# Kernel tuning notes

Measured on AMD Instinct MI355X. Metric: run time of the kernel, lower is better.

Reference implementation:

```python
"""Interleaved hybrid streaming-encoder trunk, DEPTH layers.

Layer i uses token mixer (i mod 2): 0 -> multi-head latent attention (MLA, DeepSeek-V3
style: low-rank q / kv compression, decoupled rotary key shared by all heads) with a
block-causal chunk mask (CHUNK frames); 1 -> forgetting attention (FoX) with per-head
data-dependent forget gates and strict per-frame causality, no positional encoding.
Every mixer is followed by a dense SwiGLU FFN. Post-norm DeepNorm residuals:
    x <- LayerNorm(alpha * x + sublayer(x)),  alpha = (2*DEPTH)^(1/4).

Inputs:  x (BATCH, SEQ, D_MODEL) float32, positions (BATCH, SEQ) int32 (absolute stream
         positions used by the MLA rotary key), plus per-layer parameters stacked over
         the layers that use them.
Output:  (BATCH, SEQ, D_MODEL).
"""
import jax, jax.numpy as jnp
from jax import lax

D_MODEL = 2048
BATCH = 4
SEQ = 4096
DEPTH = 2

CHUNK = 64
Q_BLOCK = 128
N_MIXERS = 2
N_MLA_LAYERS = (DEPTH + 1) // 2
N_FOX_LAYERS = DEPTH // 2

MLA_HEADS = 16
MLA_NOPE_DIM = 128
MLA_ROPE_DIM = 64
MLA_V_DIM = 128
MLA_Q_RANK = 512
MLA_KV_RANK = 512
MLA_IN_DIM = MLA_Q_RANK + MLA_KV_RANK + MLA_ROPE_DIM
ROPE_THETA = 10000.0

FOX_HEADS = 16
FOX_HEAD_DIM = 128
FOX_WIDTH = FOX_HEADS * FOX_HEAD_DIM

FFN_HIDDEN = -(-(8 * D_MODEL) // (3 * 256)) * 256

DEEPNORM_ALPHA = float((2 * DEPTH) ** 0.25)
DEEPNORM_BETA = float((8 * DEPTH) ** -0.25)
LN_EPS = 1e-5
RMS_EPS = 1e-6
NEG_INF = -1e30


def layer_norm(x, g, b):
    xf = x.astype(jnp.float32)
    mu = jnp.mean(xf, axis=-1, keepdims=True)
    var = jnp.mean(jnp.square(xf - mu), axis=-1, keepdims=True)
    y = (xf - mu) * lax.rsqrt(var + LN_EPS)
    return (y * g.astype(jnp.float32) + b.astype(jnp.float32)).astype(x.dtype)


def rms_norm(x, g):
    xf = x.astype(jnp.float32)
    y = xf * lax.rsqrt(jnp.mean(jnp.square(xf), axis=-1, keepdims=True) + RMS_EPS)
    return (y * g.astype(jnp.float32)).astype(x.dtype)


def rope_tables(positions, dim):
    inv_freq = ROPE_THETA ** (-jnp.arange(0, dim, 2, dtype=jnp.float32) / dim)
    ang = positions.astype(jnp.float32)[..., None] * inv_freq
    return jnp.cos(ang), jnp.sin(ang)


def apply_rope(t, cos, sin):
    half = t.shape[-1] // 2
    t1 = t[..., :half].astype(jnp.float32)
    t2 = t[..., half:].astype(jnp.float32)
    out = jnp.concatenate([t1 * cos - t2 * sin, t2 * cos + t1 * sin], axis=-1)
    return out.astype(t.dtype)


def to_blocks(t):
    b, s = t.shape[0], t.shape[1]
    return jnp.moveaxis(t.reshape(b, s // Q_BLOCK, Q_BLOCK, *t.shape[2:]), 1, 0)


def from_blocks(t):
    n, b = t.shape[0], t.shape[1]
    return jnp.moveaxis(t, 0, 1).reshape(b, n * Q_BLOCK, *t.shape[3:])


def mla_mixer(x, cos, sin, w_in, q_norm_g, w_q_up, kv_norm_g, w_kv_up, w_o):
    b, s, _ = x.shape
    h = jnp.einsum('bsd,de->bse', x, w_in)
    c_q = h[..., :MLA_Q_RANK]
    c_kv = h[..., MLA_Q_RANK:MLA_Q_RANK + MLA_KV_RANK]
    k_rope = h[..., MLA_Q_RANK + MLA_KV_RANK:]
    q = jnp.einsum('bsr,re->bse', rms_norm(c_q, q_norm_g), w_q_up)
    q = q.reshape(b, s, MLA_HEADS, MLA_NOPE_DIM + MLA_ROPE_DIM)
    q_nope = q[..., :MLA_NOPE_DIM]
    q_rope = apply_rope(q[..., MLA_NOPE_DIM:], cos[:, :, None, :], sin[:, :, None, :])
    k_rope = apply_rope(k_rope, cos, sin)
    kv = jnp.einsum('bsr,re->bse', rms_norm(c_kv, kv_norm_g), w_kv_up)
    kv = kv.reshape(b, s, MLA_HEADS, MLA_NOPE_DIM + MLA_V_DIM)
    k_nope = kv[..., :MLA_NOPE_DIM]
    v = kv[..., MLA_NOPE_DIM:]
    scale = (MLA_NOPE_DIM + MLA_ROPE_DIM) ** -0.5
    k_chunk = jnp.arange(s) // CHUNK

    def block(args):
        i, qn, qr = args
        sc = (jnp.einsum('bqhn,bkhn->bhqk', qn, k_nope)
              + jnp.einsum('bqhr,bkr->bhqk', qr, k_rope)).astype(jnp.float32) * scale
        q_chunk = (i * Q_BLOCK + jnp.arange(Q_BLOCK)) // CHUNK
        allowed = k_chunk[None, :] <= q_chunk[:, None]
        sc = jnp.where(allowed, sc, NEG_INF)
        p = jax.nn.softmax(sc, axis=-1).astype(v.dtype)
        return jnp.einsum('bhqk,bkhv->bqhv', p, v)

    n_blk = s // Q_BLOCK
    o = lax.map(block, (jnp.arange(n_blk), to_blocks(q_nope), to_blocks(q_rope)))
    o = from_blocks(o).reshape(b, s, MLA_HEADS * MLA_V_DIM)
    return jnp.einsum('bse,ed->bsd', o, w_o)


def fox_mixer(x, w_in, b_f, w_o):
    b, s, _ = x.shape
    h = jnp.einsum('bsd,de->bse', x, w_in)
    q = h[..., :FOX_WIDTH].reshape(b, s, FOX_HEADS, FOX_HEAD_DIM)
    k = h[..., FOX_WIDTH:2 * FOX_WIDTH].reshape(b, s, FOX_HEADS, FOX_HEAD_DIM)
    v = h[..., 2 * FOX_WIDTH:3 * FOX_WIDTH].reshape(b, s, FOX_HEADS, FOX_HEAD_DIM)
    f_logit = h[..., 3 * FOX_WIDTH:].astype(jnp.float32) + b_f.astype(jnp.float32)
    log_f = jax.nn.log_sigmoid(f_logit)
    c = jnp.cumsum(log_f, axis=1)
    c_k = jnp.transpose(c, (0, 2, 1))
    scale = FOX_HEAD_DIM ** -0.5
    k_pos = jnp.arange(s)

    def block(args):
        i, qb, cb = args
        sc = jnp.einsum('bqhd,bkhd->bhqk', qb, k).astype(jnp.float32) * scale
        sc = sc + jnp.transpose(cb, (0, 2, 1))[..., None] - c_k[:, :, None, :]
        q_pos = i * Q_BLOCK + jnp.arange(Q_BLOCK)
        sc = jnp.where(k_pos[None, :] <= q_pos[:, None], sc, NEG_INF)
        p = jax.nn.softmax(sc, axis=-1).astype(v.dtype)
        return jnp.einsum('bhqk,bkhd->bqhd', p, v)

    n_blk = s // Q_BLOCK
    o = lax.map(block, (jnp.arange(n_blk), to_blocks(q), to_blocks(c)))
    o = from_blocks(o).reshape(b, s, FOX_WIDTH)
    return jnp.einsum('bse,ed->bsd', o, w_o)


def swiglu_ffn(x, w_gu, w_down):
    gu = jnp.einsum('bsd,df->bsf', x, w_gu)
    g, u = gu[..., :FFN_HIDDEN], gu[..., FFN_HIDDEN:]
    return jnp.einsum('bsf,fd->bsd', jax.nn.silu(g) * u, w_down)


def _dense(key, shape, fan_in, scale=1.0):
    return jax.random.normal(key, shape, jnp.float32) * (scale * fan_in ** -0.5)


def setup_inputs(seed: int = 0) -> dict:
    key = jax.random.key(seed)
    ks = jax.random.split(key, 24)
    NA, NF, L, D = N_MLA_LAYERS, N_FOX_LAYERS, DEPTH, D_MODEL
    beta = DEEPNORM_BETA
    x = jax.random.normal(ks[0], (BATCH, SEQ, D), jnp.float32)
    offset = jax.random.randint(ks[1], (BATCH, 1), 0, 1024, dtype=jnp.int32) * CHUNK
    positions = (offset + jnp.arange(SEQ, dtype=jnp.int32)[None, :]).astype(jnp.int32)

    mla_w_in = _dense(ks[2], (NA, D, MLA_IN_DIM), D)
    mla_q_norm_g = 1.0 + 0.02 * jax.random.normal(ks[3], (NA, MLA_Q_RANK), jnp.float32)
    mla_w_q_up = _dense(ks[4], (NA, MLA_Q_RANK, MLA_HEADS * (MLA_NOPE_DIM + MLA_ROPE_DIM)), MLA_Q_RANK)
    mla_kv_norm_g = 1.0 + 0.02 * jax.random.normal(ks[5], (NA, MLA_KV_RANK), jnp.float32)
    wk = _dense(ks[6], (NA, MLA_KV_RANK, MLA_HEADS, MLA_NOPE_DIM), MLA_KV_RANK)
    wv = _dense(ks[7], (NA, MLA_KV_RANK, MLA_HEADS, MLA_V_DIM), MLA_KV_RANK, beta)
    mla_w_kv_up = jnp.concatenate([wk, wv], axis=-1).reshape(
        NA, MLA_KV_RANK, MLA_HEADS * (MLA_NOPE_DIM + MLA_V_DIM))
    mla_w_o = _dense(ks[8], (NA, MLA_HEADS * MLA_V_DIM, D), MLA_HEADS * MLA_V_DIM, beta)

    fq = _dense(ks[9], (NF, D, FOX_WIDTH), D)
    fk = _dense(ks[10], (NF, D, FOX_WIDTH), D)
    fv = _dense(ks[11], (NF, D, FOX_WIDTH), D, beta)
    ff = _dense(ks[12], (NF, D, FOX_HEADS), D, 0.1)
    fox_w_in = jnp.concatenate([fq, fk, fv, ff], axis=-1)
    fox_b_f = 4.0 + 0.5 * jax.random.normal(ks[13], (NF, FOX_HEADS), jnp.float32)
    fox_w_o = _dense(ks[14], (NF, FOX_WIDTH, D), FOX_WIDTH, beta)

    ffn_w_gu = _dense(ks[15], (L, D, 2 * FFN_HIDDEN), D, beta)
    ffn_w_down = _dense(ks[16], (L, FFN_HIDDEN, D), FFN_HIDDEN, beta)
    ln_mix_g = 1.0 + 0.02 * jax.random.normal(ks[17], (L, D), jnp.float32)
    ln_mix_b = 0.02 * jax.random.normal(ks[18], (L, D), jnp.float32)
    ln_ffn_g = 1.0 + 0.02 * jax.random.normal(ks[19], (L, D), jnp.float32)
    ln_ffn_b = 0.02 * jax.random.normal(ks[20], (L, D), jnp.float32)
    return {
        "x": x, "positions": positions,
        "mla_w_in": mla_w_in, "mla_q_norm_g": mla_q_norm_g, "mla_w_q_up": mla_w_q_up,
        "mla_kv_norm_g": mla_kv_norm_g, "mla_w_kv_up": mla_w_kv_up, "mla_w_o": mla_w_o,
        "fox_w_in": fox_w_in, "fox_b_f": fox_b_f, "fox_w_o": fox_w_o,
        "ffn_w_gu": ffn_w_gu, "ffn_w_down": ffn_w_down,
        "ln_mix_g": ln_mix_g, "ln_mix_b": ln_mix_b, "ln_ffn_g": ln_ffn_g, "ln_ffn_b": ln_ffn_b,
    }


def reference(x, positions, mla_w_in, mla_q_norm_g, mla_w_q_up, mla_kv_norm_g, mla_w_kv_up,
              mla_w_o, fox_w_in, fox_b_f, fox_w_o, ffn_w_gu, ffn_w_down,
              ln_mix_g, ln_mix_b, ln_ffn_g, ln_ffn_b):
    cos, sin = rope_tables(positions, MLA_ROPE_DIM)
    for i in range(DEPTH):
        j = i // N_MIXERS
        if i % N_MIXERS == 0:
            mix = mla_mixer(x, cos, sin, mla_w_in[j], mla_q_norm_g[j], mla_w_q_up[j],
                            mla_kv_norm_g[j], mla_w_kv_up[j], mla_w_o[j])
        else:
            mix = fox_mixer(x, fox_w_in[j], fox_b_f[j], fox_w_o[j])
        x = layer_norm(DEEPNORM_ALPHA * x + mix, ln_mix_g[i], ln_mix_b[i])
        x = layer_norm(DEEPNORM_ALPHA * x + swiglu_ffn(x, ffn_w_gu[i], ffn_w_down[i]),
                       ln_ffn_g[i], ln_ffn_b[i])
    return x
```

## Files before the change

kernel.hip:

```cpp
#include <hip/hip_runtime.h>
#include <hip/hip_cooperative_groups.h>
#include <hip/hip_bf16.h>
#include <cstdio>
#include <cstdint>
namespace cg = cooperative_groups;
#ifndef ONE_LAUNCH
#define ONE_LAUNCH 1
#endif
__device__ __forceinline__ int lane_opaque() { int l; asm volatile("v_mbcnt_lo_u32_b32 %0, -1, 0\n\tv_mbcnt_hi_u32_b32 %0, -1, %0" : "=v"(l)); return l; }
#define LAS __attribute__((address_space(3)))
#define XB_TMO      128
#define XB_XCNT(j)  (256  + 64 * (j))
#define XB_XSUB(j)  (1280 + 64 * (j))
#define XB_XGEN(j)  (2304 + 64 * (j))
#define XB_TOP      3328
#define XB_TOPGEN   3392
#define XCD_BAR_WORDS 3456
#define XB_SPIN_CAP (1u << 18)

__device__ __forceinline__ unsigned xb_ld(unsigned* p)              { return __hip_atomic_load(p, __ATOMIC_RELAXED, __HIP_MEMORY_SCOPE_AGENT); }
__device__ __forceinline__ unsigned xb_add(unsigned* p, unsigned v) { return __hip_atomic_fetch_add(p, v, __ATOMIC_RELAXED, __HIP_MEMORY_SCOPE_AGENT); }
__device__ __forceinline__ unsigned xb_xcc_id() { return (unsigned)__builtin_amdgcn_s_getreg((3 << 11) | 20) & 0xFu; }
#define XB_SPIN(cond, bar) do { unsigned _sp = 0; while (cond) { __builtin_amdgcn_s_sleep(1); \
    if ((++_sp & 255u) == 0u) { if (xb_ld(&(bar)[XB_TMO])) break; if (_sp > XB_SPIN_CAP) { atomicAdd(&(bar)[XB_TMO], 1u); break; } } } } while (0)
// ... 376 lines not shown
        if (wr == 1) PG8_BAR;
        PG8_WAIT_V(4); PG8_BAR;
        PG8_STAGE(PG8_SB(1, 0), cB + kstep, voffB); PG8_STAGE(PG8_SA(1, 0), cA + kstep, voffA); PG8_STAGE(PG8_SB(1, 1), cB + hstep + kstep, voffB);
        PG8_WAIT_V(6); PG8_BAR;
    }
    for (;;) {
        const bool has_next = S.next(ui + 1, nxt);
        const char* nA = has_next ? (const char*)g.A + (size_t)nxt.pm * tstep : cA; const char* nB = has_next ? (const char*)g.Bt + (size_t)nxt.pn * tstep : cB;
        for (int t = 0; t < nt; t += 2) {
            const bool last = (t == nt - 2);
            const char* a1 = cA + (size_t)(t + 1) * kstep;
            const char* a2 = last ? nA : cA + (size_t)(t + 2) * kstep; const char* b2 = last ? nB : cB + (size_t)(t + 2) * kstep;
            const char* a3 = a2 + kstep; const char* b3 = b2 + kstep;
            if (last && has_next) S.a_ready(nxt);
            if constexpr (SP2) {
            PG8_LDB(B0, 0, 0); PG8_LDB(B1, 0, 1); PG8_SCHED; PG8_LDA(At, 0, 0); PG8_STAGE(PG8_SA(1, 1), a1 + hstep, voffA);
            PG8_WAIT_V(8); PG8_WAIT_L(0); PG8_BAR; PG8_MMA(0, 0, At, B0); PG8_MMA(0, 1, At, B1); PG8_BAR; PG8_SCHED;
            PG8_LDA(At, 0, 1); PG8_STAGE(PG8_SB(0, 0), b2, voffB); PG8_STAGE(PG8_SB(0, 1), b2 + hstep, voffB); PG8_STAGE(PG8_SA(0, 0), a2, voffA);
            PG8_WAIT_V(8); PG8_WAIT_L(0); PG8_BAR; PG8_MMA(1, 0, At, B0); PG8_MMA(1, 1, At, B1); PG8_BAR; PG8_SCHED;
            PG8_LDB(B0, 1, 0); PG8_LDB(B1, 1, 1); PG8_SCHED; PG8_LDA(At, 1, 0); PG8_STAGE(PG8_SA(0, 1), a2 + hstep, voffA);
            PG8_WAIT_V(8); PG8_WAIT_L(0); PG8_BAR; PG8_MMA(0, 0, At, B0); PG8_MMA(0, 1, At, B1); PG8_BAR; PG8_SCHED;
            PG8_LDA(At, 1, 1); PG8_STAGE(PG8_SB(1, 0), b3, voffB); PG8_STAGE(PG8_SB(1, 1), b3 + hstep, voffB); PG8_STAGE(PG8_SA(1, 0), a3, voffA);
            PG8_WAIT_V(8); PG8_WAIT_L(0); PG8_BAR; PG8_MMA(1, 0, At, B0); PG8_MMA(1, 1, At, B1); PG8_BAR; PG8_SCHED;
            } else {
            PG8_LDB(B0, 0, 0); PG8_SCHED; PG8_LDA(At, 0, 0); PG8_STAGE(PG8_SA(1, 1), a1 + hstep, voffA);
            PG8_WAIT_L(8); PG8_BAR; PG8_WAIT_L(0); PG8_MMA(0, 0, At, B0); PG8_BAR; PG8_SCHED;
            PG8_LDB(B1, 0, 1); PG8_STAGE(PG8_SB(0, 0), b2, voffB);
            PG8_BAR; PG8_WAIT_L(0); PG8_MMA(0, 1, At, B1); PG8_BAR;
            PG8_LDA(At, 0, 1); PG8_STAGE(PG8_SA(0, 0), a2, voffA);
            PG8_BAR; PG8_WAIT_L(0); PG8_MMA(1, 0, At, B0); PG8_BAR; PG8_SCHED;
            PG8_STAGE(PG8_SB(0, 1), b2 + hstep, voffB);
            PG8_WAIT_V(6); PG8_BAR; PG8_MMA(1, 1, At, B1); PG8_BAR;
            PG8_LDB(B0, 1, 0); PG8_SCHED; PG8_LDA(At, 1, 0); PG8_STAGE(PG8_SA(0, 1), a2 + hstep, voffA);
            PG8_WAIT_L(8); PG8_BAR; PG8_WAIT_L(0); PG8_MMA(0, 0, At, B0); PG8_BAR; PG8_SCHED;
            PG8_LDB(B1, 1, 1); PG8_STAGE(PG8_SB(1, 0), b3, voffB);
            PG8_BAR; PG8_WAIT_L(0); PG8_MMA(0, 1, At, B1); PG8_BAR;
            PG8_LDA(At, 1, 1); PG8_STAGE(PG8_SA(1, 0), a3, voffA);
            PG8_BAR; PG8_WAIT_L(0); PG8_MMA(1, 0, At, B0); PG8_BAR; PG8_SCHED;
            PG8_STAGE(PG8_SB(1, 1), b3 + hstep, voffB);
            PG8_WAIT_V(6); PG8_BAR; PG8_MMA(1, 1, At, B1); PG8_BAR;
            }
        }
        if constexpr (ALIGN_EPI) { if (wr == 0) PG8_BAR; }
        if constexpr (!Epi::AFTER_DRAIN) { E(acc, cur, wr, wc, fr, fq);
#ifdef XEPI2
            for (int q_ = 0; q_ < XEPI2; ++q_) { asm volatile("" ::: "memory"); E(acc, cur, wr, wc, fr, fq); }
#endif
            S.done(cur); }
        if (!has_next) break;
#pragma unroll
        for (int a = 0; a < 2; ++a)
#pragma unroll
            for (int b = 0; b < 2; ++b)
#pragma unroll
                for (int m = 0; m < 4; ++m)
#pragma unroll
                    for (int n = 0; n < 2; ++n) acc[a][b][m][n] = (f32x4){0.f, 0.f, 0.f, 0.f};
        cur = nxt; cA = nA; cB = nB; ++ui;
        if constexpr (ALIGN_EPI) { if (wr == 1) PG8_BAR; }
    }
    PG8_WAIT_V(0);
    if constexpr (!ALIGN_EPI) { if (wr == 0) PG8_BAR; }
    PG8_BAR;
    if constexpr (Epi::AFTER_DRAIN) { E.fused(acc, cur, wr, wc, fr, fq, lds, wid, lane); S.done(cur); }
#undef PG8_SA
#undef PG8_SB
#undef PG8_STAGE
#undef PG8_LDA
#undef PG8_LDB
#undef PG8_MMA
#undef PG8_WAIT_V
#undef PG8_WAIT_L
#undef PG8_BAR
#undef PG8_SCHED
}
}
namespace att {
using bf16 = __hip_bfloat16;
typedef short bf16x8 __attribute__((ext_vector_type(8)));
typedef short s16x4 __attribute__((ext_vector_type(4)));
typedef float f32x16 __attribute__((ext_vector_type(16)));
typedef float f32x4 __attribute__((ext_vector_type(4)));
typedef unsigned u32x4 __attribute__((ext_vector_type(4)));
template <class A, class Bt> struct same_t { static constexpr bool v = false; };
template <class A> struct same_t<A, A> { static constexpr bool v = true; };

#define KSWZ(row, colB) ((row) * 256 + ((colB) ^ (((row) & 7) << 4)))
#define SBAR() __builtin_amdgcn_sched_barrier(0)
__device__ __forceinline__ int v_st(int k, int c) { const int kk = (k & ~0xC) | ((k & 4) << 1) | ((k & 8) >> 1); return ((kk >> 3) * 4 + (c >> 5)) * 512 + ((kk & 7) * 32 + (c & 31)) * 2; }
__device__ __forceinline__ int v_rd_base(int lane) { return ((lane & 3) << 3) | (((lane >> 2) & 3) << 6) | (((lane >> 4) & 1) << 5) | (((lane >> 5) & 1) << 8); }
constexpr int v_rd_off(int d0, int ks, int half) { return d0 * 512 + ks * 4096 + half * 2048; }
__device__ __forceinline__ int crow(int r, int hi) { return (r & 3) + 8 * (r >> 2) + 4 * hi; }
__device__ __forceinline__ unsigned cvtpk(float lo, float hi) {
    unsigned r; asm volatile("v_cvt_pk_bf16_f32 %0, %1, %2" : "=v"(r) : "v"(lo), "v"(hi)); return r;
}
__device__ __forceinline__ bf16x8 pack8(f32x4 a, f32x4 b) {
    u32x4 w = {cvtpk(a[0], a[1]), cvtpk(a[2], a[3]), cvtpk(b[0], b[1]), cvtpk(b[2], b[3])};
    return *reinterpret_cast<bf16x8*>(&w);
}
template <class T> __device__ __forceinline__ bf16x8 load8(const T* p) {
    if constexpr (same_t<T, float>::v) { return pack8(*(const f32x4*)p, *(const f32x4*)(p + 4)); }
    else { return *reinterpret_cast<const bf16x8*>(p); }
}
__device__ __forceinline__ void mask_tile(f32x16& p0, f32x16& p1, int dq, unsigned W) {
    const float NEG = -__builtin_inff();
#pragma unroll
    for (int r = 0; r < 16; ++r) {
        const int c = (r & 3) + 8 * (r >> 2);
        if ((unsigned)(dq - c) >= W) p0[r] = NEG;
        if ((unsigned)(dq - c - 32) >= W) p1[r] = NEG;
    }
}
constexpr int SHM_V = 16384;
template <int DQK> struct ACfg { static constexpr float SCALE = DQK == 192 ? 0.07216878364870323f : 0.08838834764831845f; };
constexpr float THR = 8.f;
template <int DQK>
__device__ __forceinline__ void partialSM(f32x16& p0, f32x16& p1, float& m_reg, float& mn, float& alpha) {
    constexpr float SCALE = ACfg<DQK>::SCALE;
    float pmax = p0[0]; for (int r = 1; r < 16; ++r) pmax = fmaxf(pmax, p0[r]); for (int r = 0; r < 16; ++r) pmax = fmaxf(pmax, p1[r]);
    { auto rr = __builtin_amdgcn_permlane32_swap(__float_as_uint(pmax), __float_as_uint(pmax), false, false);
      pmax = fmaxf(__uint_as_float(rr[0]), __uint_as_float(rr[1])); }
    constexpr float C2 = 1.4426950408889634f * SCALE;
    if (__builtin_expect(__all((pmax - m_reg) * SCALE <= THR), 1)) { mn = m_reg; alpha = 1.f; }
    else { mn = fmaxf(m_reg, pmax); alpha = __builtin_amdgcn_exp2f((m_reg - mn) * C2); m_reg = mn; }
    const float mnL = -mn * C2;
    for (int r = 0; r < 16; ++r) p0[r] = fmaf(p0[r], C2, mnL); for (int r = 0; r < 16; ++r) p1[r] = fmaf(p1[r], C2, mnL);
    for (int r = 0; r < 16; ++r) p0[r] = __builtin_amdgcn_exp2f(p0[r]);
}
template <int DQK, bool FOX>
__device__ __forceinline__ void qkt(f32x16& p0, f32x16& p1, const char* kl, const float* cb  , int r32, int hi, const bf16x8* qr) {
    if constexpr (FOX) {
#pragma unroll
        for (int i = 0; i < 4; ++i) { const f32x4 a = *(const f32x4*)(cb + 8 * i), b = *(const f32x4*)(cb + 32 + 8 * i);
            p0[4 * i] = a[0]; p0[4 * i + 1] = a[1]; p0[4 * i + 2] = a[2]; p0[4 * i + 3] = a[3];
            p1[4 * i] = b[0]; p1[4 * i + 1] = b[1]; p1[4 * i + 2] = b[2]; p1[4 * i + 3] = b[3]; }
    } else { p0 = f32x16{}; p1 = f32x16{}; }
    const char* krow = kl + r32 * 256; const int x16 = (r32 & 15) << 4;
#pragma unroll
    for (int d0 = 0; d0 < 8; ++d0) { const char* a = krow + (((d0 * 2 + hi) << 4) ^ x16);
        bf16x8 b0 = *reinterpret_cast<const bf16x8*>(a);
        bf16x8 b1 = *reinterpret_cast<const bf16x8*>(a + 32 * 256);
        p0 = __builtin_amdgcn_mfma_f32_32x32x16_bf16(b0, qr[d0], p0, 0, 0, 0);
        p1 = __builtin_amdgcn_mfma_f32_32x32x16_bf16(b1, qr[d0], p1, 0, 0, 0); }
    if constexpr (DQK == 192) {
        const char* rrow = kl + 16384 + r32 * 128; const int x8 = ((r32 >> 1) & 7) << 4;
#pragma unroll
        for (int d0 = 0; d0 < 4; ++d0) { const char* a = rrow + (((d0 * 2 + hi) << 4) ^ x8);
            bf16x8 b0 = *reinterpret_cast<const bf16x8*>(a);
            bf16x8 b1 = *reinterpret_cast<const bf16x8*>(a + 32 * 128);
            p0 = __builtin_amdgcn_mfma_f32_32x32x16_bf16(b0, qr[8 + d0], p0, 0, 0, 0);
            p1 = __builtin_amdgcn_mfma_f32_32x32x16_bf16(b1, qr[8 + d0], p1, 0, 0, 0); }
    }
}
__device__ __forceinline__ void finishSM(f32x16& p0, f32x16& p1, float alpha, float& l_reg, bf16x8& pa0, bf16x8& pa1, bf16x8& pa2, bf16x8& pa3) {
    for (int r = 0; r < 16; ++r) p1[r] = __builtin_amdgcn_exp2f(p1[r]);
    float ps = 0; for (int r = 0; r < 16; ++r) ps += p0[r]; for (int r = 0; r < 16; ++r) ps += p1[r];
    { auto rr = __builtin_amdgcn_permlane32_swap(__float_as_uint(ps), __float_as_uint(ps), false, false);
      ps = __uint_as_float(rr[0]) + __uint_as_float(rr[1]); }
    l_reg = l_reg * alpha + ps;
#define PK4(P, B_, OUT) do { unsigned a0 = cvtpk(P[B_+0], P[B_+1]), a1 = cvtpk(P[B_+2], P[B_+3]);                          \
        unsigned b0 = cvtpk(P[B_+4], P[B_+5]), b1 = cvtpk(P[B_+6], P[B_+7]);                                             \
        auto r0 = __builtin_amdgcn_permlane32_swap(a0, b0, false, false); auto r1 = __builtin_amdgcn_permlane32_swap(a1, b1, false, false); \
        u32x4 w = {r0[0], r1[0], r0[1], r1[1]}; OUT = *reinterpret_cast<bf16x8*>(&w); } while (0)
    PK4(p0, 0, pa0); PK4(p0, 8, pa1); PK4(p1, 0, pa2); PK4(p1, 8, pa3);
#undef PK4
}
__device__ __forceinline__ void pv_tile(f32x16* o, int vb0  , bf16x8 pa0, bf16x8 pa1, bf16x8 pa2, bf16x8 pa3) {
#define TRRD(dst, off) asm volatile("ds_read_b64_tr_b16 %0, %1 offset:%2" : "=&v"(dst) : "v"(vb0), "i"(off) : "memory")
#define PV_RD(L, H, ks) do { constexpr int b_ = (ks) * 4096; TRRD(L[0], b_); TRRD(H[0], b_ + 2048); TRRD(L[1], b_ + 512); TRRD(H[1], b_ + 512 + 2048); \
        TRRD(L[2], b_ + 1024); TRRD(H[2], b_ + 1024 + 2048); TRRD(L[3], b_ + 1536); TRRD(H[3], b_ + 1536 + 2048); } while (0)
#define PV_MM(L, H, pa) do { _Pragma("unroll") for (int d0 = 0; d0 < 4; ++d0) \
        o[d0] = __builtin_amdgcn_mfma_f32_32x32x16_bf16(pa, (bf16x8){L[d0][0], L[d0][1], L[d0][2], L[d0][3], H[d0][0], H[d0][1], H[d0][2], H[d0][3]}, o[d0], 0, 0, 0); } while (0)
#define PV_WAIT(n) do { asm volatile("s_waitcnt lgkmcnt(" #n ")" ::: "memory"); SBAR(); } while (0)
    s16x4 la[4], ha[4], lb[4], hb[4];
    PV_RD(la, ha, 0); PV_RD(lb, hb, 1);
    PV_WAIT(8); PV_MM(la, ha, pa0); SBAR();
    PV_RD(la, ha, 2);
    PV_WAIT(8); PV_MM(lb, hb, pa1); SBAR();
    PV_RD(lb, hb, 3);
    PV_WAIT(8); PV_MM(la, ha, pa2); SBAR();
    PV_WAIT(0); PV_MM(lb, hb, pa3);
#undef PV_RD
#undef PV_MM
#undef PV_WAIT
#undef TRRD
}
constexpr int SEQ = 4096, NHEAD = 16, TOKP = 2048;
template <int DQK, bool FOX>
__device__ __forceinline__ void attn_phase(char* lds, LAS unsigned char* ldsl, const bf16* __restrict__ Q, const bf16* __restrict__ Kn, const bf16* __restrict__ Kr, const bf16* __restrict__ V,
                                           bf16* __restrict__ O, const float* __restrict__ logf, int G, int bid, const int wid) {
    constexpr int QP = NHEAD * DQK;
    constexpr int SLOT = DQK == 192 ? 40960 : 32768;
    constexpr int VOFF = DQK == 192 ? 24576 : 16384;
    const int lane = lane_opaque(), tid = wid * 64 + lane, r32 = lane & 31, hi = lane >> 5;
    float* wsb = (float*)(lds + 3 * SLOT); float* ws = wsb + wid * 64; float* li_l = ws; float* al_l = ws + 32;
    float* Cb = wsb + 8 * 64;
    float* scn = Cb + 4096;
    unsigned koff0, koff1, voff0, voff1, roff;
    { const int q0 = wid * 128 + lane, q1 = q0 + 64;
      { const int row = q0 >> 4, src = (q0 & 15) ^ (row & 15); koff0 = (unsigned)(row * TOKP + src * 8) * 2u; }
      { const int row = q1 >> 4, src = (q1 & 15) ^ (row & 15); koff1 = (unsigned)(row * TOKP + src * 8) * 2u; }
      { const int s = q0 >> 5, w = q0 & 31, kk = (s >> 2) * 8 + (w >> 2), c = (s & 3) * 32 + (w & 3) * 8, k = (kk & ~0xC) | ((kk & 4) << 1) | ((kk & 8) >> 1); voff0 = (unsigned)(k * TOKP + c) * 2u; }
      { const int s = q1 >> 5, w = q1 & 31, kk = (s >> 2) * 8 + (w >> 2), c = (s & 3) * 32 + (w & 3) * 8, k = (kk & ~0xC) | ((kk & 4) << 1) | ((kk & 8) >> 1); voff1 = (unsigned)(k * TOKP + c) * 2u; }
      { const int q = wid * 64 + lane, row = q >> 3, src = (q & 7) ^ ((row >> 1) & 7); roff = (unsigned)(row * 64 + src * 8) * 2u; } }
    const int vrd = (int)(uintptr_t)lds + VOFF + v_rd_base(lane);
#define A_GLDS(gp_, lp_) __builtin_amdgcn_global_load_lds((const unsigned*)(gp_), (LAS unsigned*)(lp_), 16, 0, 0)
#define A_DMA(kb_, slot_) do { LAS unsigned char* d_ = ldsl + (slot_) * SLOT + wid * 2048; const char* kg_ = (const char*)(Kh + (size_t)(kb_) * TOKP); const char* vg_ = (const char*)(Vh + (size_t)(kb_) * TOKP); \
        A_GLDS(kg_ + koff0, d_); A_GLDS(kg_ + koff1, d_ + 1024);                                                        \
        if constexpr (DQK == 192) A_GLDS((const char*)(Krh + (size_t)(kb_) * 64) + roff, ldsl + (slot_) * SLOT + 16384 + wid * 1024); \
        A_GLDS(vg_ + voff0, d_ + VOFF); A_GLDS(vg_ + voff1, d_ + VOFF + 1024); } while (0)
#define A_BAR() do { asm volatile("s_waitcnt lgkmcnt(0)" ::: "memory"); __builtin_amdgcn_s_barrier(); asm volatile("" ::: "memory"); } while (0)
#define A_VMW(n) do { if constexpr (DQK == 192) { if ((n) == 1) asm volatile("s_waitcnt vmcnt(5)" ::: "memory"); else asm volatile("s_waitcnt vmcnt(0)" ::: "memory"); } \
                      else { if ((n) == 1) asm volatile("s_waitcnt vmcnt(4)" ::: "memory"); else asm volatile("s_waitcnt vmcnt(0)" ::: "memory"); } } while (0)
    for (int L = bid; L < 512; L += G) {
        const int xcd = L & 7, idx = L >> 3, bh = xcd + 8 * (idx >> 3), x = idx & 7, b = bh >> 4, h = bh & 15;
        const size_t row0 = (size_t)b * SEQ;
        const bf16* Kh = Kn + row0 * TOKP + h * 128; const bf16* Vh = V + row0 * TOKP + h * 128; const bf16* Krh = Kr + row0 * 64;
        for (int pass = 0; pass < 2; ++pass) {
            const int qb = pass ? 15 - x : x, P0 = qb * 256, NT = P0 / 64 + 4;
            __syncthreads();
            A_DMA(0, 0); A_DMA(64, 1);
            if constexpr (FOX) {
                float v[8]; float s = 0.f; const int k0 = tid * 8; const bool on = k0 < P0 + 256;
#pragma unroll
                for (int j = 0; j < 8; ++j) { v[j] = on ? logf[(row0 + k0 + j) * 16 + h] : 0.f; }
#pragma unroll
                for (int j = 0; j < 8; ++j) { s += v[j]; v[j] = s; }
                float inc = s;
#pragma unroll
                for (int o_ = 1; o_ < 64; o_ <<= 1) { const float t_ = __shfl_up(inc, o_); if (lane >= o_) inc += t_; }
                if (lane == 63) scn[wid] = inc;
                __syncthreads();
                float base = inc - s;
                for (int w_ = 0; w_ < wid; ++w_) base += scn[w_];
                if (on) {
#pragma unroll
                    for (int j = 0; j < 8; ++j) Cb[k0 + j] = -(base + v[j]) * 11.313708498984761f;
                }
            }
            bf16x8 qr[DQK / 16];
            { int qoff = r32 * QP + hi * 8; asm volatile("" : "+v"(qoff));
              const bf16* qp = Q + (row0 + P0 + wid * 32) * QP + h * DQK + qoff;
#pragma unroll
              for (int d0 = 0; d0 < DQK / 16; ++d0) qr[d0] = *reinterpret_cast<const bf16x8*>(qp + d0 * 16); }
            asm volatile("s_waitcnt vmcnt(0)" ::: "memory");
#pragma unroll
            for (int d0 = 0; d0 < DQK / 16; ++d0) asm volatile("" : "+v"(qr[d0]));
            A_BAR();
            const int qlo = P0 + wid * 32, qloE = FOX ? qlo : (qlo | 63), qhiE = FOX ? qlo + 31 : (qlo | 63), qm = (FOX ? (qlo + r32) : ((qlo + r32) | 63)) - 4 * hi;
            float m_reg = -1e30f, l_reg = 0.f; f32x16 o[4] = {};
            f32x16 p0, p1; float mn, alpha; bf16x8 pa0, pa1, pa2, pa3;
#define A_RESC(a) do { if (__any((a) < 1.f)) { if (hi == 0) al_l[r32] = (a); asm volatile("s_waitcnt lgkmcnt(0)" ::: "memory");              \
                     for (int d_ = 0; d_ < 4; ++d_) for (int r = 0; r < 16; ++r) o[d_][r] *= al_l[crow(r, hi)]; } } while (0)
            int sc = 0, s2 = 2;
#pragma unroll 1
            for (int t = 0; t < NT; ++t) { const int kb_ = t * 64; const int kn_ = (t + 2 < NT ? t + 2 : NT - 1) * 64;
                const bool act_ = kb_ <= qhiE;
                if (act_) { SBAR(); qkt<DQK, FOX>(p0, p1, lds + sc * SLOT, Cb + kb_ + 4 * hi, r32, hi, qr); SBAR(); }
                A_DMA(kn_, s2);
                SBAR();
                if (act_) { if (kb_ + 63 > qloE) mask_tile(p0, p1, qm - kb_, 1u << 30);
                    partialSM<DQK>(p0, p1, m_reg, mn, alpha); finishSM(p0, p1, alpha, l_reg, pa0, pa1, pa2, pa3);
                    A_RESC(alpha); SBAR();
                    pv_tile(o, vrd + sc * SLOT, pa0, pa1, pa2, pa3); SBAR(); }
                A_VMW(1);
                A_BAR();
                sc = sc == 2 ? 0 : sc + 1; s2 = s2 == 2 ? 0 : s2 + 1; }
            A_VMW(0);
            if (hi == 0) li_l[r32] = l_reg; asm volatile("s_waitcnt lgkmcnt(0)" ::: "memory");
            bf16* Ow = O + (row0 + P0 + wid * 32) * TOKP + h * 128;
            int obase = hi * 4 * TOKP + r32; asm volatile("" : "+v"(obase));
#pragma unroll
            for (int r = 0; r < 16; ++r) { const int orow = (r & 3) + 8 * (r >> 2); const float rl = __builtin_amdgcn_rcpf(li_l[orow + 4 * hi]);
#pragma unroll
                for (int d0 = 0; d0 < 4; ++d0) { const float v = o[d0][r] * rl; const float vn = __shfl_xor(v, 1);
                    if ((r32 & 1) == 0) *(unsigned*)(Ow + obase + orow * TOKP + d0 * 32) = cvtpk(v, vn); } }
#undef A_RESC
        }
    }
#undef A_GLDS
#undef A_DMA
#undef A_BAR
#undef A_VMW
}
#undef SBAR
}
typedef unsigned short bf16_t;
typedef float f32x4 __attribute__((ext_vector_type(4)));
typedef unsigned u32x4 __attribute__((ext_vector_type(4)));
typedef unsigned u32x2 __attribute__((ext_vector_type(2)));
constexpr int M = 16384, DM = 2048, FFH = 5632, NPH = 17;
constexpr float ALPHA = 1.4142135623730951f;
constexpr size_t MiB = 1u << 20;
constexpr size_t WS_WIN0 = 1 * MiB, WS_WQUP = 6 * MiB, WS_WKVUP = 9 * MiB, WS_WO0 = 13 * MiB, WS_WIN1 = 21 * MiB, WS_WO1 = 46 * MiB,
                 WS_WGU0 = 54 * MiB, WS_WGU1 = 98 * MiB, WS_WDN0 = 142 * MiB, WS_WDN1 = 164 * MiB, WS_TAB = 186 * MiB, WS_LOGF = 190 * MiB,
                 WS_PART = 191 * MiB, WS_XB = 192 * MiB, WS_R = 256 * MiB;
constexpr size_t WS_Q = WS_R, WS_H0 = WS_R, WS_K = WS_R + 96 * MiB, WS_V = WS_R + 160 * MiB, WS_O = WS_R + 224 * MiB, WS_CQN = WS_R + 288 * MiB, WS_CKVN = WS_R + 304 * MiB, WS_KROPE = WS_R + 320 * MiB;
constexpr size_t WS_FQ = WS_R, WS_FK = WS_R + 64 * MiB, WS_FV = WS_R + 128 * MiB, WS_HFF = WS_R;
constexpr int LDS_BYTES = 147456;
#ifndef GALIGN
#define GALIGN true
#endif
#ifndef GSP2
#define GSP2 true
#endif

__device__ __forceinline__ unsigned cvtpk2(float lo, float hi) { unsigned r; asm volatile("v_cvt_pk_bf16_f32 %0, %1, %2" : "=v"(r) : "v"(lo), "v"(hi)); return r; }
__device__ __forceinline__ float wave_sum(float v) {
#pragma unroll
    for (int o = 1; o < 64; o <<= 1) v += __shfl_xor(v, o);
    return v;
}
__device__ __forceinline__ void transpose_item(const float* __restrict__ W, int K, int nsrc, int ndst, bf16_t* __restrict__ WT, LAS unsigned char* scr, int item, int lane, int kind) {
    const int nblk = ndst / 64, kb = item / nblk, nb = item - kb * nblk, k0 = 128 * kb, n0 = 64 * nb;
    int src0 = n0; bool ropeblk = false;
    if (kind == 2) { const int t = n0 >> 8, bj = (n0 >> 7) & 1, j = n0 & 127; src0 = bj * FFH + t * 128 + j; }
    if (kind == 1) ropeblk = (n0 % 192) == 128;
    const int nn = (lane & 15) * 4, kp = lane >> 4; const bool valid = src0 + nn < nsrc;
    int pr[4];
#pragma unroll
    for (int e = 0; e < 4; ++e) { const int j = nn + e; pr[e] = (ropeblk ? (j < 32 ? 2 * j : 2 * (j - 32) + 1) : j) * 272 + kp * 4; }
    const float* wp = W + (size_t)(k0 + 2 * kp) * nsrc + src0 + nn;
#pragma unroll
    for (int h = 0; h < 2; ++h) { f32x4 va[8], vb[8];
#pragma unroll
        for (int i = 0; i < 8; ++i) { va[i] = (f32x4){0.f, 0.f, 0.f, 0.f}; vb[i] = va[i];
            if (valid) { const float* p = wp + (size_t)(8 * (8 * h + i)) * nsrc; va[i] = *(const f32x4*)p; vb[i] = *(const f32x4*)(p + nsrc); } }
#pragma unroll
        for (int i = 0; i < 8; ++i) { const int ko = (8 * h + i) * 16;
            *(LAS unsigned*)(scr + pr[0] + ko) = cvtpk2(va[i][0], vb[i][0]); *(LAS unsigned*)(scr + pr[1] + ko) = cvtpk2(va[i][1], vb[i][1]);
            *(LAS unsigned*)(scr + pr[2] + ko) = cvtpk2(va[i][2], vb[i][2]); *(LAS unsigned*)(scr + pr[3] + ko) = cvtpk2(va[i][3], vb[i][3]); } }
    asm volatile("s_waitcnt lgkmcnt(0)" ::: "memory");
#pragma unroll
    for (int j = 0; j < 16; ++j) { const int q = j * 64 + lane, row = q >> 4, c = q & 15;
        const u32x4 o = *(const LAS u32x4*)(scr + row * 272 + c * 16);
        *(u32x4*)(WT + (size_t)(n0 + row) * K + k0 + 8 * c) = o; }
    asm volatile("s_waitcnt lgkmcnt(0)" ::: "memory");
}
__device__ const float INV_FREQ[32] = {1.0f, 0.7498942017555237f, 0.5623413324356079f, 0.4216965138912201f, 0.3162277638912201f, 0.23713737726211548f, 0.17782793939113617f, 0.1333521455526352f, 0.10000000149011612f, 0.0749894231557846f, 0.05623413249850273f, 0.04216964915394783f, 0.03162277489900589f, 0.023713737726211548f, 0.017782794311642647f, 0.013335213996469975f, 0.009999999776482582f, 0.007498942315578461f, 0.005623413249850273f, 0.0042169648222625256f, 0.003162277629598975f, 0.0023713738191872835f, 0.0017782794311642647f, 0.0013335214462131262f, 0.0010000000474974513f, 0.0007498941849917173f, 0.000562341301701963f, 0.0004216965171508491f, 0.0003162277571391314f, 0.00023713737027719617f, 0.00017782794020604342f, 0.0001333521504420787f};

struct Args { const float* in[17]; const int* pos; float* out; unsigned char* ws; int ph_lo, ph_hi; };

__device__ __forceinline__ void phase_prep(const Args& a, unsigned char* ws, LAS unsigned char* ldsl, int bid, int G, int tid, int wid, int lane) {
    LAS unsigned char* scr = ldsl + wid * 17408;
    const int gw = bid * 8 + wid, NGW = G * 8;
    constexpr int I0 = 16 * 20, I1 = 4 * 48, I2 = 4 * 64, I3 = 16 * 32, I4 = 16 * 97, I5 = 16 * 32, I6 = 16 * 176, I8 = 44 * 32;
    constexpr int NIT = I0 + I1 + I2 + I3 + I4 + I5 + 2 * I6 + 2 * I8;
    for (int it = gw; it < NIT; it += NGW) {
        int r = it;
        if (r < I6) { transpose_item(a.in[11], 2048, 11264, 11264, (bf16_t*)(ws + WS_WGU0), scr, r, lane, 2); continue; } r -= I6;
        if (r < I6) { transpose_item(a.in[11] + (size_t)2048 * 11264, 2048, 11264, 11264, (bf16_t*)(ws + WS_WGU1), scr, r, lane, 2); continue; } r -= I6;
        if (r < I8) { transpose_item(a.in[12], 5632, 2048, 2048, (bf16_t*)(ws + WS_WDN0), scr, r, lane, 0); continue; } r -= I8;
        if (r < I8) { transpose_item(a.in[12] + (size_t)5632 * 2048, 5632, 2048, 2048, (bf16_t*)(ws + WS_WDN1), scr, r, lane, 0); continue; } r -= I8;
        if (r < I4) { transpose_item(a.in[8], 2048, 6160, 6208, (bf16_t*)(ws + WS_WIN1), scr, r, lane, 0); continue; } r -= I4;
        if (r < I0) { transpose_item(a.in[2], 2048, 1088, 1280, (bf16_t*)(ws + WS_WIN0), scr, r, lane, 0); continue; } r -= I0;
        if (r < I1) { transpose_item(a.in[4], 512, 3072, 3072, (bf16_t*)(ws + WS_WQUP), scr, r, lane, 1); continue; } r -= I1;
        if (r < I2) { transpose_item(a.in[6], 512, 4096, 4096, (bf16_t*)(ws + WS_WKVUP), scr, r, lane, 0); continue; } r -= I2;
        if (r < I3) { transpose_item(a.in[7], 2048, 2048, 2048, (bf16_t*)(ws + WS_WO0), scr, r, lane, 0); continue; } r -= I3;
        transpose_item(a.in[10], 2048, 2048, 2048, (bf16_t*)(ws + WS_WO1), scr, r, lane, 0);
    }
    { const f32x4* x4 = (const f32x4*)a.in[0]; u32x4* o = (u32x4*)(ws + WS_XB); const size_t n8 = (size_t)M * DM / 8;
      const size_t stride = (size_t)G * 512;
      for (size_t i = (size_t)bid * 512 + tid; i < n8; i += 4 * stride) { f32x4 v0[4], v1[4];
#pragma unroll
          for (int u = 0; u < 4; ++u) { const size_t j = i + u * stride; if (j < n8) { v0[u] = x4[2 * j]; v1[u] = x4[2 * j + 1]; } }
#pragma unroll
          for (int u = 0; u < 4; ++u) { const size_t j = i + u * stride; if (j < n8) { u32x4 w; w.x = cvtpk2(v0[u][0], v0[u][1]); w.y = cvtpk2(v0[u][2], v0[u][3]); w.z = cvtpk2(v1[u][0], v1[u][1]); w.w = cvtpk2(v1[u][2], v1[u][3]); o[j] = w; } } } }
    { float* tab = (float*)(ws + WS_TAB);
      for (int i = bid * 512 + tid; i < M * 32; i += G * 512) { const int row = i >> 5, j = i & 31;
          const float ang = (float)a.pos[row] * INV_FREQ[j]; const double ad = (double)ang;
          const double kq = __builtin_rint(ad * 0.15915494309189535); const float rf = (float)__builtin_fma(-kq, 6.283185307179586, ad);
          tab[2 * (size_t)i] = cosf(rf); tab[2 * (size_t)i + 1] = sinf(rf); } }
}
__device__ __forceinline__ void phase_ln(float* XR, bf16_t* xb, const float* __restrict__ g, const float* __restrict__ bta, int bid, int G, int wid, int lane) {
    const int gw = bid * 8 + wid, NGW = G * 8;
    for (int row = gw; row < M; row += NGW) {
        f32x4* xr = (f32x4*)(XR + (size_t)row * DM) + lane; f32x4 v[8]; float s = 0.f;
#pragma unroll
        for (int j = 0; j < 8; ++j) { v[j] = xr[64 * j]; s += (v[j][0] + v[j][1]) + (v[j][2] + v[j][3]); }
        const float mean = wave_sum(s) * (1.f / DM); float s2 = 0.f;
#pragma unroll
        for (int j = 0; j < 8; ++j) { v[j] = v[j] - mean; s2 += (v[j][0] * v[j][0] + v[j][1] * v[j][1]) + (v[j][2] * v[j][2] + v[j][3] * v[j][3]); }
        const float rstd = 1.0f / sqrtf(wave_sum(s2) * (1.f / DM) + 1e-5f);
        u32x2* ob = (u32x2*)(xb + (size_t)row * DM) + lane;
#pragma unroll
        for (int j = 0; j < 8; ++j) { const f32x4 gg = ((const f32x4*)g)[lane + 64 * j], bb = ((const f32x4*)bta)[lane + 64 * j]; const f32x4 y = v[j] * rstd * gg + bb;
            xr[64 * j] = y; u32x2 w; w.x = cvtpk2(y[0], y[1]); w.y = cvtpk2(y[2], y[3]); ob[64 * j] = w; }
    }
}
__device__ __forceinline__ void phase_mla_norm(const float* __restrict__ h0, bf16_t* cqn, bf16_t* ckvn, bf16_t* krope, const float* __restrict__ gq, const float* __restrict__ gkv, const float* __restrict__ tab,
                                               int bid, int G, int wid, int lane) {
    const int gw = bid * 8 + wid, NGW = G * 8;
    for (int row = gw; row < M; row += NGW) {
        const float* hr = h0 + (size_t)row * 1280;
#pragma unroll
        for (int part = 0; part < 2; ++part) {
            const f32x4 a0 = *(const f32x4*)(hr + part * 512 + lane * 8), a1 = *(const f32x4*)(hr + part * 512 + lane * 8 + 4);
            float ss = (a0[0] * a0[0] + a0[1] * a0[1]) + (a0[2] * a0[2] + a0[3] * a0[3]) + (a1[0] * a1[0] + a1[1] * a1[1]) + (a1[2] * a1[2] + a1[3] * a1[3]);
            const float rstd = 1.0f / sqrtf(wave_sum(ss) * (1.f / 512.f) + 1e-6f);
            const float* gp = (part ? gkv : gq) + lane * 8; const f32x4 g0 = *(const f32x4*)gp, g1 = *(const f32x4*)(gp + 4);
            const f32x4 y0 = a0 * rstd * g0, y1 = a1 * rstd * g1;
            u32x4 w; w.x = cvtpk2(y0[0], y0[1]); w.y = cvtpk2(y0[2], y0[3]); w.z = cvtpk2(y1[0], y1[1]); w.w = cvtpk2(y1[2], y1[3]);
            *(u32x4*)((part ? ckvn : cqn) + (size_t)row * 512 + lane * 8) = w;
        }
        if (lane < 32) { const float t1 = hr[1024 + lane], t2 = hr[1024 + 32 + lane]; const float c = tab[((size_t)row * 32 + lane) * 2], s = tab[((size_t)row * 32 + lane) * 2 + 1];
            *(unsigned*)(krope + (size_t)row * 64 + 2 * lane) = cvtpk2(t1 * c - t2 * s, t2 * c + t1 * s); }
    }
}

__global__ void __launch_bounds__(512) mega_fwd(Args a) {
    extern __shared__ __attribute__((aligned(16))) unsigned char lds[];
    cg::grid_group grid = cg::this_grid();
    const int wid = __builtin_amdgcn_readfirstlane(threadIdx.x >> 6), G = gridDim.x, bid = blockIdx.x;
#define LANE_TID const int lane = lane_opaque(), tid = wid * 64 + lane; (void)tid
    unsigned char* ws = a.ws; LAS unsigned char* ldsl = (LAS unsigned char*)lds;
    const int lo = a.ph_lo, hi = a.ph_hi;
    float* XR = a.out; bf16_t* xb = (bf16_t*)(ws + WS_XB);
#ifndef PHMASK
#define PHMASK 0x1ffff
#endif
#define IN(k) (((PHMASK >> (k)) & 1) && lo <= (k) && (k) < hi)
    volatile LAS unsigned* bst = (volatile LAS unsigned*)(ldsl + LDS_BYTES - 64);
    { LANE_TID; if (tid < 2) bst[tid] = 0u; }
    __syncthreads();
    XcdBarrier bar; bar.bar = (unsigned*)ws; bar.x = 0; bar.st = bst;
#define SEAM(k) do { if ((k) + 1 < hi) { const bool t0_ = (wid == 0) && (lane_opaque() == 0); if ((k) == 0) { grid.sync(); bar = xcd_barrier_post((unsigned*)ws, bst, t0_); } else xcd_barrier(bar, t0_); } } while (0)
#ifndef REP_PH
#define REP_PH -1
#define REP_N 0
#endif
#define REPS(k) for (int rep_ = 0; rep_ < ((k) == REP_PH ? 1 + REP_N : 1); ++rep_)
#define GEMM(EpiT, E, Ap, Bp, N_, K_) do { pg8::Gemm g_{(const bf16_t*)(Ap), (const bf16_t*)(Bp), M, (N_), (K_)}; pg8::StaticOrder S_; S_.init(M, (N_), G, bid); \
        pg8::gemm_phase<EpiT, pg8::StaticOrder, GALIGN, GSP2>(ldsl, g_, S_, E, wid); } while (0)
    const bool fusedLN = (G == 256) && lo == 0 && hi == NPH;
// ... 89 lines not shown
```

Before: 3.873 ms.

## Software-pipeline FoX attention: overlap next tile QK^T with current softmax/PV

For the FoX attention path, the K and V tiles are split into separate LDS rings, with K prefetched three tiles ahead and V two ahead. The QK^T and partial softmax of tile t+1 are interleaved with the finish-softmax and PV of tile t, so MFMA work overlaps the exp/reduction work. The PV product is restructured to loop over the output column blocks, with one wait per block. This adds a second score-register set, which raises register pressure. The LDS slot arithmetic is also more intricate, which risks correctness or occupancy.

New measurement: 3.866 ms. About the same (-0.2%).

```diff
diff --git a/kernel.hip b/kernel.hip
--- a/kernel.hip
+++ b/kernel.hip
@@ -552,6 +552,20 @@
             p1 = __builtin_amdgcn_mfma_f32_32x32x16_bf16(b1, qr[8 + d0], p1, 0, 0, 0); }
     }
 }
+
+__device__ __forceinline__ void pv_tile_d0(f32x16* o, int vb0, bf16x8 pa0, bf16x8 pa1, bf16x8 pa2, bf16x8 pa3) {
+#define TRRD(dst, off) asm volatile("ds_read_b64_tr_b16 %0, %1 offset:%2" : "=&v"(dst) : "v"(vb0), "i"(off) : "memory")
+#define PV_D0(d0) do { s16x4 l0, l1, l2, l3, h0, h1, h2, h3; constexpr int b_ = (d0) * 512;   \
+        TRRD(l0, b_); TRRD(h0, b_ + 2048); TRRD(l1, b_ + 4096); TRRD(h1, b_ + 6144); TRRD(l2, b_ + 8192); TRRD(h2, b_ + 10240); TRRD(l3, b_ + 12288); TRRD(h3, b_ + 14336); \
+        asm volatile("s_waitcnt lgkmcnt(0)" ::: "memory"); SBAR();   \
+        o[d0] = __builtin_amdgcn_mfma_f32_32x32x16_bf16(pa0, (bf16x8){l0[0], l0[1], l0[2], l0[3], h0[0], h0[1], h0[2], h0[3]}, o[d0], 0, 0, 0);   \
+        o[d0] = __builtin_amdgcn_mfma_f32_32x32x16_bf16(pa1, (bf16x8){l1[0], l1[1], l1[2], l1[3], h1[0], h1[1], h1[2], h1[3]}, o[d0], 0, 0, 0);   \
+        o[d0] = __builtin_amdgcn_mfma_f32_32x32x16_bf16(pa2, (bf16x8){l2[0], l2[1], l2[2], l2[3], h2[0], h2[1], h2[2], h2[3]}, o[d0], 0, 0, 0);   \
+        o[d0] = __builtin_amdgcn_mfma_f32_32x32x16_bf16(pa3, (bf16x8){l3[0], l3[1], l3[2], l3[3], h3[0], h3[1], h3[2], h3[3]}, o[d0], 0, 0, 0); } while (0)
+    PV_D0(0); PV_D0(1); PV_D0(2); PV_D0(3);
+#undef PV_D0
+#undef TRRD
+}
 __device__ __forceinline__ void finishSM(f32x16& p0, f32x16& p1, float alpha, float& l_reg, bf16x8& pa0, bf16x8& pa1, bf16x8& pa2, bf16x8& pa3) {
     for (int r = 0; r < 16; ++r) p1[r] = __builtin_amdgcn_exp2f(p1[r]);
     float ps = 0; for (int r = 0; r < 16; ++r) ps += p0[r]; for (int r = 0; r < 16; ++r) ps += p1[r];
@@ -592,6 +606,8 @@
     constexpr int QP = NHEAD * DQK;
     constexpr int SLOT = DQK == 192 ? 40960 : 32768;
     constexpr int VOFF = DQK == 192 ? 24576 : 16384;
+    constexpr bool PIPE = FOX;
+    constexpr int KSZ = SLOT - 16384, VRING = 3 * KSZ;
     const int lane = lane_opaque(), tid = wid * 64 + lane, r32 = lane & 31, hi = lane >> 5;
     float* wsb = (float*)(lds + 3 * SLOT); float* ws = wsb + wid * 64; float* li_l = ws; float* al_l = ws + 32;
     float* Cb = wsb + 8 * 64;
@@ -609,6 +625,11 @@
         A_GLDS(kg_ + koff0, d_); A_GLDS(kg_ + koff1, d_ + 1024);                                                        \
         if constexpr (DQK == 192) A_GLDS((const char*)(Krh + (size_t)(kb_) * 64) + roff, ldsl + (slot_) * SLOT + 16384 + wid * 1024); \
         A_GLDS(vg_ + voff0, d_ + VOFF); A_GLDS(vg_ + voff1, d_ + VOFF + 1024); } while (0)
+#define A_DMAK(kb_, slot_) do { LAS unsigned char* d_ = ldsl + (slot_) * KSZ + wid * 2048; const char* kg_ = (const char*)(Kh + (size_t)(kb_) * TOKP);       \
+        A_GLDS(kg_ + koff0, d_); A_GLDS(kg_ + koff1, d_ + 1024);                                                        \
+        if constexpr (DQK == 192) A_GLDS((const char*)(Krh + (size_t)(kb_) * 64) + roff, ldsl + (slot_) * KSZ + 16384 + wid * 1024); } while (0)
+#define A_DMAV(kb_, slot_) do { LAS unsigned char* d_ = ldsl + VRING + (slot_) * 16384 + wid * 2048; const char* vg_ = (const char*)(Vh + (size_t)(kb_) * TOKP); \
+        A_GLDS(vg_ + voff0, d_); A_GLDS(vg_ + voff1, d_ + 1024); } while (0)
 #define A_BAR() do { asm volatile("s_waitcnt lgkmcnt(0)" ::: "memory"); __builtin_amdgcn_s_barrier(); asm volatile("" ::: "memory"); } while (0)
 #define A_VMW(n) do { if constexpr (DQK == 192) { if ((n) == 1) asm volatile("s_waitcnt vmcnt(5)" ::: "memory"); else asm volatile("s_waitcnt vmcnt(0)" ::: "memory"); } \
                       else { if ((n) == 1) asm volatile("s_waitcnt vmcnt(4)" ::: "memory"); else asm volatile("s_waitcnt vmcnt(0)" ::: "memory"); } } while (0)
@@ -619,9 +640,10 @@
         for (int pass = 0; pass < 2; ++pass) {
             const int qb = pass ? 15 - x : x, P0 = qb * 256, NT = P0 / 64 + 4;
             __syncthreads();
-            A_DMA(0, 0); A_DMA(64, 1);
+            if constexpr (PIPE) { A_DMAK(0, 0); A_DMAK(64, 1); A_DMAV(0, 0); A_DMAK(128, 2); A_DMAV(64, 1); }
+            else { A_DMA(0, 0); A_DMA(64, 1); }
             if constexpr (FOX) {
-                float v[8]; float s = 0.f; const int k0 = tid * 8; const bool on = k0 < P0 + 256;
+                float v[8]; float s = 0.f; int k0 = tid * 8; asm volatile("" : "+v"(k0)); const bool on = k0 < P0 + 256;
 #pragma unroll
                 for (int j = 0; j < 8; ++j) { v[j] = on ? logf[(row0 + k0 + j) * 16 + h] : 0.f; }
 #pragma unroll
@@ -652,6 +674,27 @@
             f32x16 p0, p1; float mn, alpha; bf16x8 pa0, pa1, pa2, pa3;
 #define A_RESC(a) do { if (__any((a) < 1.f)) { if (hi == 0) al_l[r32] = (a); asm volatile("s_waitcnt lgkmcnt(0)" ::: "memory");              \
                      for (int d_ = 0; d_ < 4; ++d_) for (int r = 0; r < 16; ++r) o[d_][r] *= al_l[crow(r, hi)]; } } while (0)
+            if constexpr (PIPE) {
+                const int vrp = (int)(uintptr_t)lds + VRING + v_rd_base(lane);
+                f32x16 q0, q1; float alP, alQ;
+                SBAR(); qkt<DQK, FOX>(p0, p1, lds, Cb + 4 * hi, r32, hi, qr); SBAR();
+                if (63 > qloE) mask_tile(p0, p1, qm, 1u << 30);
+                partialSM<DQK>(p0, p1, m_reg, mn, alP); SBAR();
+                int s0 = 0, s1 = 1, s2 = 2;
+#define A_PSTEP(t, LAST, PX0, PX1, alX, PY0, PY1, alY) do { const int kb_ = (t) * 64;                                      \
+                    SBAR(); if (!(LAST)) qkt<DQK, FOX>(PY0, PY1, lds + s1 * KSZ, Cb + kb_ + 64 + 4 * hi, r32, hi, qr);     \
+                    finishSM(PX0, PX1, alX, l_reg, pa0, pa1, pa2, pa3); SBAR();                                            \
+                    { const int k3_ = ((t) + 3 < NT ? (t) + 3 : NT - 1) * 64, v2_ = ((t) + 2 < NT ? (t) + 2 : NT - 1) * 64; A_DMAK(k3_, s0); A_DMAV(v2_, s2); }   \
+                    SBAR(); pv_tile_d0(o, vrp + s0 * 16384, pa0, pa1, pa2, pa3); SBAR();                                   \
+                    if (!(LAST)) { if (kb_ + 127 > qloE) mask_tile(PY0, PY1, qm - kb_ - 64, 1u << 30);                     \
+                        partialSM<DQK>(PY0, PY1, m_reg, mn, alY); A_RESC(alY); SBAR(); }                                   \
+                    A_VMW(1); A_BAR();                                                                                     \
+                    { const int t_ = s0; s0 = s1; s1 = s2; s2 = t_; } } while (0)
+#pragma unroll 1
+                for (int t = 0; t < NT - 2; t += 2) { A_PSTEP(t, false, p0, p1, alP, q0, q1, alQ); A_PSTEP(t + 1, false, q0, q1, alQ, p0, p1, alP); }
+                A_PSTEP(NT - 2, false, p0, p1, alP, q0, q1, alQ); A_PSTEP(NT - 1, true, q0, q1, alQ, p0, p1, alP);
+#undef A_PSTEP
+            } else {
             int sc = 0, s2 = 2;
 #pragma unroll 1
             for (int t = 0; t < NT; ++t) { const int kb_ = t * 64; const int kn_ = (t + 2 < NT ? t + 2 : NT - 1) * 64;
@@ -666,6 +709,7 @@
                 A_VMW(1);
                 A_BAR();
                 sc = sc == 2 ? 0 : sc + 1; s2 = s2 == 2 ? 0 : s2 + 1; }
+            }
             A_VMW(0);
             if (hi == 0) li_l[r32] = l_reg; asm volatile("s_waitcnt lgkmcnt(0)" ::: "memory");
             bf16* Ow = O + (row0 + P0 + wid * 32) * TOKP + h * 128;
@@ -680,6 +724,8 @@
     }
 #undef A_GLDS
 #undef A_DMA
+#undef A_DMAK
+#undef A_DMAV
 #undef A_BAR
 #undef A_VMW
 }
```
